# Performance work log

Hardware: AMD Instinct MI355X
Metric: run time of the kernel (lower is better)

The kernel has to match this reference:

```python
import math
import jax, jax.numpy as jnp
from jax import lax
import numpy as np

D_MODEL = 1024
BATCH = 32
SEQ = 256
DEPTH = 2
DEC_BATCH = 2
DEC_SEQ = 2048
PAST_LEN = 256

GRID_W = 64
EPS = 1e-6
H_A = 4
DK_A = 128
DV_A = 128
W_A = H_A * DV_A
CHUNK_A = 16
H_B = 4
DH_B = 64
DV_B = 2 * DH_B
W_B = H_B * DV_B
Q_BLOCK = 128
ROPE_BASE = 10000.0
G_C = 4
DG_C = 128
W_C = G_C * DG_C
N_BRANCH = 3
IN_SIZES = (H_A * DK_A, H_A * DK_A, H_A * DK_A, W_A, W_A,
            H_B * 2 * DH_B, H_B * 2 * DH_B, W_B, W_B,
            W_C, W_C, N_BRANCH * D_MODEL)
D_IN = 3 * H_A * DK_A + 2 * W_A + 4 * H_B * DH_B + 2 * W_B + 2 * W_C + N_BRANCH * D_MODEL


def rms_norm(x, g):
    xf = x.astype(jnp.float32)
    y = xf * lax.rsqrt(jnp.mean(xf * xf, axis=-1, keepdims=True) + EPS)
    return (y * g.astype(jnp.float32)).astype(x.dtype)


def rope_angles(pos):
    nf = DH_B // 4
    inv = ROPE_BASE ** (-jnp.arange(nf, dtype=jnp.float32) / nf)
    ang = pos[:, None] * inv[None, :]
    return jnp.cos(ang), jnp.sin(ang)


def axial_rope(x, rope):
    (cos_r, sin_r), (cos_c, sin_c) = rope
    half = DH_B // 2
    nf = half // 2
    xf = x.astype(jnp.float32)

    def rot(xa, cos, sin):
        cos = cos[None, :, None, None, :]
        sin = sin[None, :, None, None, :]
        x1, x2 = xa[..., :nf], xa[..., nf:]
        return jnp.concatenate([x1 * cos - x2 * sin, x1 * sin + x2 * cos], axis=-1)

    out = jnp.concatenate([rot(xf[..., :half], cos_r, sin_r),
                           rot(xf[..., half:], cos_c, sin_c)], axis=-1)
    return out.astype(x.dtype)


def hgrn2_chunked(q, k, logf, v, s0):
    B, T, H, _ = q.shape
    C = CHUNK_A
    N = T // C

    def chunks(a):
        return a.astype(jnp.float32).reshape(B, N, C, H, a.shape[-1])

    q, k, logf, v = chunks(q), chunks(k), chunks(logf), chunks(v)
    G = jnp.cumsum(logf, axis=2)
    lower = jnp.tril(jnp.ones((C, C), dtype=bool))[None, None, :, :, None, None]
    decay = jnp.exp(jnp.where(lower, G[:, :, :, None] - G[:, :, None, :], -jnp.inf))
    attn = jnp.einsum('bnthk,bnshk,bntshk->bnhts', q, k, decay)
    o_intra = jnp.einsum('bnhts,bnshv->bnthv', attn, v)
    g_end = G[:, :, -1]
    u = jnp.einsum('bnshk,bnshv->bnhkv', k * jnp.exp(g_end[:, :, None] - G), v)

    def step(s, inp):
        d_n, u_n = inp
        return d_n[..., None] * s + u_n, s

    s_fin, s_start = lax.scan(step, s0, (jnp.moveaxis(jnp.exp(g_end), 1, 0),
                                         jnp.moveaxis(u, 1, 0)))
    o_inter = jnp.einsum('bnthk,nbhkv->bnthv', q * jnp.exp(G), s_start)
    return (o_intra + o_inter).reshape(B, T, H, -1), s_fin


def diff_attention(q, k, v, lam):
    B, Tq = q.shape[0], q.shape[1]
    qb = jnp.moveaxis(q.reshape(B, Tq // Q_BLOCK, Q_BLOCK, H_B, 2, DH_B), 1, 0)

    def block(q_blk):
        s = jnp.einsum('bqhmd,bkhmd->bhmqk', q_blk, k).astype(jnp.float32)
        p = jax.nn.softmax(s, axis=-1)
        w = (p[:, :, 0] - lam * p[:, :, 1]).astype(v.dtype)
        return jnp.einsum('bhqk,bkhe->bqhe', w, v)

    o = lax.map(block, qb)
    return jnp.moveaxis(o, 0, 1).reshape(B, Tq, H_B, DV_B)


def fourier_mix(u):
    B, T, _ = u.shape
    ug = u.astype(jnp.float32).reshape(B, T, G_C, DG_C)
    f = jnp.fft.fft2(ug, axes=(1, 3), norm='ortho').real
    return f.reshape(B, T, W_C).astype(u.dtype)


def trunk_layer(x, cond, layer, lb, lw, ctx=None, rope=None):
    (ada_w, ada_b, norm_g, w_in, hgrn_g, qn_g, kn_g, lam_p, sub_g,
     w_br_a, w_br_b, w_br_c, w_out) = lw
    B, T, _ = x.shape
    mod = jax.nn.silu(cond) @ ada_w + ada_b
    shift, scale, gate = jnp.split(mod, 3, axis=-1)
    h = rms_norm(x, norm_g) * (1.0 + scale[:, None, :]) + shift[:, None, :]
    split_idx = np.cumsum(IN_SIZES)[:-1].tolist()
    qa, ffa, fba, ia, za, qb, kb, vb, zb, uc, zc, gts = jnp.split(h @ w_in, split_idx, axis=-1)

    q_a = jax.nn.silu(qa).reshape(B, T, H_A, DK_A)
    i_a = ia.reshape(B, T, H_A, DV_A)
    if ctx is None:
        s0 = jnp.zeros((B, 2, H_A, DK_A, DV_A), jnp.float32)
    else:
        s0 = ctx[2].astype(jnp.float32)
    o_dirs = []
    finals = []
    for d, fraw in enumerate((ffa, fba)):
        lbd = lb[d]
        logf = jnp.logaddexp(jnp.log(lbd), jnp.log1p(-lbd) + jax.nn.log_sigmoid(fraw.astype(jnp.float32)))
        logf = logf.reshape(B, T, H_A, DK_A)
        k_a = -jnp.expm1(logf)
        if d == 0:
            o_d, s_fin = hgrn2_chunked(q_a, k_a, logf, i_a, s0[:, 0])
        else:
            o_d, s_fin = hgrn2_chunked(q_a[:, ::-1], k_a[:, ::-1], logf[:, ::-1], i_a[:, ::-1], s0[:, 1])
            o_d = o_d[:, ::-1]
        o_dirs.append(o_d)
        finals.append(s_fin)
    o_a = rms_norm(o_dirs[0] + o_dirs[1], hgrn_g.reshape(H_A, DV_A)).astype(x.dtype)
    y_a = o_a.reshape(B, T, W_A) * jax.nn.silu(za)

    q_b = rms_norm(qb.reshape(B, T, H_B, 2, DH_B), qn_g)
    k_b = rms_norm(kb.reshape(B, T, H_B, 2, DH_B), kn_g)
    v_b = vb.reshape(B, T, H_B, DV_B)
    if ctx is None:
        k_all, v_all = k_b, v_b
    else:
        q_b = axial_rope(q_b, rope)
        k_all = jnp.concatenate([axial_rope(k_b, rope), ctx[0].astype(k_b.dtype)], axis=1)
        v_all = jnp.concatenate([v_b, ctx[1].astype(v_b.dtype)], axis=1)
    lam_init = 0.8 - 0.6 * math.exp(-0.3 * layer)
    lp = lam_p.astype(jnp.float32)
    lam = jnp.exp(jnp.sum(lp[0] * lp[1])) - jnp.exp(jnp.sum(lp[2] * lp[3])) + lam_init
    o_b = diff_attention(q_b * (DH_B ** -0.5), k_all, v_all, lam)
    y_b = (rms_norm(o_b, sub_g) * (1.0 - lam_init)).reshape(B, T, W_B) * jax.nn.silu(zb)

    y_c = fourier_mix(uc) * jax.nn.silu(zc)

    g = jax.nn.sigmoid(gts).reshape(B, T, N_BRANCH, D_MODEL)
    merged = (g[:, :, 0] * (y_a @ w_br_a) + g[:, :, 1] * (y_b @ w_br_b)
              + g[:, :, 2] * (y_c @ w_br_c))
    x_new = x + gate[:, None, :] * (merged @ w_out)
    if ctx is None:
        return x_new, k_b, v_b, jnp.stack(finals, axis=1)
    return x_new


def setup_inputs(seed: int = 0) -> dict:
    key = jax.random.key(seed)
    ks = jax.random.split(key, 21)
    f32 = jnp.float32
    n = lambda k, s: jax.random.normal(k, s, f32)
    return {
        'x_prompt': n(ks[0], (BATCH, SEQ, D_MODEL)),
        'x_sample': n(ks[1], (DEC_BATCH, DEC_SEQ, D_MODEL)),
        'c': n(ks[2], (DEC_BATCH, D_MODEL)),
        'cache_diff_k': n(ks[3], (DEC_BATCH, DEPTH, PAST_LEN, H_B, 2, DH_B)),
        'cache_diff_v': n(ks[4], (DEC_BATCH, DEPTH, PAST_LEN, H_B, DV_B)),
        'state_hgrn': 0.5 * n(ks[5], (DEC_BATCH, DEPTH, 2, H_A, DK_A, DV_A)),
        'c_ctx': n(ks[6], (D_MODEL,)),
        'ada_w': n(ks[7], (DEPTH, D_MODEL, 3 * D_MODEL)) * D_MODEL ** -0.5,
        'ada_b': 0.02 * n(ks[8], (DEPTH, 3 * D_MODEL)),
        'norm_g': 1.0 + 0.02 * n(ks[9], (DEPTH, D_MODEL)),
        'w_in': n(ks[10], (DEPTH, D_MODEL, D_IN)) * D_MODEL ** -0.5,
        'hgrn_lb': n(ks[11], (DEPTH, 2, H_A * DK_A)),
        'hgrn_norm_g': 1.0 + 0.02 * n(ks[12], (DEPTH, W_A)),
        'diff_qn_g': 1.0 + 0.02 * n(ks[13], (DEPTH, DH_B)),
        'diff_kn_g': 1.0 + 0.02 * n(ks[14], (DEPTH, DH_B)),
        'diff_lambda': 0.1 * n(ks[15], (DEPTH, 4, DH_B)),
        'diff_subln_g': 1.0 + 0.02 * n(ks[16], (DEPTH, DV_B)),
        'w_branch_a': n(ks[17], (DEPTH, W_A, D_MODEL)) * W_A ** -0.5,
        'w_branch_b': n(ks[18], (DEPTH, W_B, D_MODEL)) * W_B ** -0.5,
        'w_branch_c': n(ks[19], (DEPTH, W_C, D_MODEL)) * W_C ** -0.5,
        'w_out': n(ks[20], (DEPTH, D_MODEL, D_MODEL)) * D_MODEL ** -0.5,
    }


def reference(x_prompt, x_sample, c, cache_diff_k, cache_diff_v, state_hgrn, c_ctx,
              ada_w, ada_b, norm_g, w_in, hgrn_lb, hgrn_norm_g, diff_qn_g, diff_kn_g,
              diff_lambda, diff_subln_g, w_branch_a, w_branch_b, w_branch_c, w_out):
    lb_all = jnp.cumsum(jax.nn.softmax(hgrn_lb.astype(jnp.float32), axis=0), axis=0)
    lb_all = lb_all - lb_all[0]
    n_rows = x_sample.shape[1] // GRID_W
    pos_row = jnp.repeat(jnp.arange(n_rows, dtype=jnp.float32), GRID_W)
    pos_col = jnp.tile(jnp.arange(GRID_W, dtype=jnp.float32), n_rows)
    rope = (rope_angles(pos_row), rope_angles(pos_col))
    cond_ctx = jnp.broadcast_to(c_ctx, (x_prompt.shape[0], D_MODEL))

    xp = x_prompt
    xs = x_sample
    new_k, new_v, new_s = [], [], []
    for l in range(DEPTH):
        lw = (ada_w[l], ada_b[l], norm_g[l], w_in[l], hgrn_norm_g[l], diff_qn_g[l],
              diff_kn_g[l], diff_lambda[l], diff_subln_g[l], w_branch_a[l],
              w_branch_b[l], w_branch_c[l], w_out[l])
        xp, k_c, v_c, s_c = trunk_layer(xp, cond_ctx, l, lb_all[l], lw)
        new_k.append(k_c)
        new_v.append(v_c)
        new_s.append(s_c)
        xs = trunk_layer(xs, c, l, lb_all[l], lw,
                         ctx=(cache_diff_k[:, l], cache_diff_v[:, l], state_hgrn[:, l]),
                         rope=rope)
    new_cache_diff_k = jnp.stack(new_k, axis=1)
    new_cache_diff_v = jnp.stack(new_v, axis=1)
    new_state_hgrn = jnp.stack(new_s, axis=1)
    return (xp, xs, new_cache_diff_k, new_cache_diff_v, new_state_hgrn)
```

## Files before the change

### kernel.hip

```cpp
#include <hip/hip_runtime.h>
#include <hip/hip_cooperative_groups.h>
#include <stdint.h>
#include <cstdio>
namespace cg = cooperative_groups;

typedef unsigned short u16;
using bf16x8 = __attribute__((ext_vector_type(8))) short;
using f32x4 = __attribute__((ext_vector_type(4))) float;
#define MFMA(a, b, c) __builtin_amdgcn_mfma_f32_16x16x32_bf16(a, b, c, 0, 0, 0)

constexpr int NTOK = 12288;
constexpr int NCTX = 8192;
constexpr int LDP = 5120;
constexpr int PQA = 0, PLF = 512, PIA = 1536, PZA = 2048, PQB = 2560, PKB = 3072, PZB = 3584, PUC = 4096, PZC = 4608;
constexpr float EPSV = 1e-6f;
constexpr size_t OCK = 12582912, OCV = 20971520, OST = 29360128;

constexpr size_t OFF_WIN = 0;
constexpr size_t OFF_WBR = OFF_WIN + 8704ull * 1024 * 2;
constexpr size_t OFF_WO = OFF_WBR + 3ull * 1024 * 512 * 2;
constexpr size_t OFF_H = OFF_WO + 1024ull * 1024 * 2;
constexpr size_t OFF_PROJ = OFF_H + 12288ull * 1024 * 2;
constexpr size_t OFF_R1 = OFF_PROJ + 12288ull * LDP * 2;
constexpr size_t OFF_PTC = OFF_R1;
constexpr size_t OFF_PTL = OFF_R1 + 16384ull * 512 * 2;
constexpr size_t OFF_MRG = OFF_R1;
constexpr size_t OFF_SEGU = OFF_R1 + 25165824ull;
constexpr size_t OFF_SEGD = OFF_SEGU + 256ull * 16384 * 4;
constexpr size_t OFF_VTC = OFF_SEGD + 256ull * 128 * 4;
constexpr size_t OFF_VTL = OFF_VTC + 32ull * 4 * 128 * 256 * 2;
constexpr size_t SZ_VTL = 2ull * 4 * 128 * 2304 * 2;
constexpr size_t OFF_KC = OFF_VTL + 2 * SZ_VTL;
constexpr size_t OFF_DL = OFF_KC + 2ull * 2 * 256 * 512 * 2;
constexpr size_t OFF_DC = OFF_DL + 2048ull * 4096 * 2;
constexpr size_t OFF_B1 = OFF_DC + 256ull * 512 * 2;
constexpr size_t OFF_ROPE = OFF_B1 + 256ull * 128 * 2;
constexpr size_t OFF_MOD = OFF_ROPE + 2048ull * 32 * 8;
constexpr size_t OFF_CNT = OFF_MOD + 2ull * 3 * 3072 * 4;
constexpr size_t WS_END = OFF_CNT + 256;

constexpr int LDS_TILE = 131072 + 8192;
#define DUP_MASK 0
constexpr int LDS_BYTES = LDS_TILE + 64;

struct Params {
  const float* in[21];
  float* out;
  char* ws;
};

typedef __bf16 bf16x2_t __attribute__((ext_vector_type(2)));
typedef float f32x2_t __attribute__((ext_vector_type(2)));
__device__ __forceinline__ uint32_t pack2(float a, float b) {
  f32x2_t v = {a, b};
  bf16x2_t r = __builtin_convertvector(v, bf16x2_t);
  return __builtin_bit_cast(uint32_t, r);
}
__device__ __forceinline__ u16 f2bf(float f) { return (u16)(pack2(f, 0.f) & 0xffffu); }
__device__ __forceinline__ float bf2f(u16 h) { return __uint_as_float(((uint32_t)h) << 16); }
__device__ __forceinline__ float lo2f(uint32_t u) { return __uint_as_float(u << 16); }
__device__ __forceinline__ float hi2f(uint32_t u) { return __uint_as_float(u & 0xffff0000u); }
__device__ __forceinline__ float fexp(float x) { return __builtin_amdgcn_exp2f(x * 1.4426950408889634f); }
__device__ __forceinline__ float frcp(float x) { return __builtin_amdgcn_rcpf(x); }
__device__ __forceinline__ float flog(float x) { return __builtin_amdgcn_logf(x) * 0.6931471805599453f; }
__device__ __forceinline__ float siluf(float x) { return x * frcp(1.f + fexp(-x)); }
__device__ __forceinline__ float sigmf(float x) { return frcp(1.f + fexp(-x)); }
__device__ __forceinline__ float logf_gate(float x, float lb) {
  float xc = fmaxf(x, -80.f);
  float e = fexp(-xc);
  float omf = (1.f - lb) * e * frcp(1.f + e);
  float lf = (omf < 1e-3f) ? -omf * (1.f + 0.5f * omf) : flog(1.f - omf);
  if (lb == 0.f && x < -15.f) lf = x;
  return lf;
}
__device__ __forceinline__ float neg_expm1(float lf) {
  return (lf > -0.02f) ? -lf * (1.f + lf * (0.5f + lf * 0.16666667f)) : 1.f - fexp(lf);
}
__device__ __forceinline__ int otid() { int t = threadIdx.x; asm volatile("" : "+v"(t)); return t; }

union Frag {
  bf16x8 v;
  uint4 q;
  uint2 h[2];
  uint32_t w[4];
};

__device__ __forceinline__ int lds_byte(int r, int c) {
  int st = (r >> 4) * 2 + (c >> 5), rr = r & 15, cc = c & 31, ob = rr * 64 + cc * 2;
  return st * 1024 + (ob ^ (((ob >> 9) & 1) << 5));
}

template <int TM>
__device__ __forceinline__ void gemm_kloop(const u16* __restrict__ X, int ldx, const u16* __restrict__ Y, int ldy,
                                           int K, f32x4 (&acc)[4][TM / 32], char* lds) {
  constexpr int NX = TM / 64;
  constexpr int XT = TM / 32;
  constexpr int STAGE = TM * 128 + 32768;
  const int tid = otid(), lane = tid & 63, wid = tid >> 6, wr = wid >> 2, wc = wid & 3, fr = lane & 15, fq = lane >> 4;
#pragma unroll
  for (int a = 0; a < 4; ++a)
#pragma unroll
    for (int b = 0; b < XT; ++b) acc[a][b] = f32x4{0.f, 0.f, 0.f, 0.f};
  uint4 xr[NX], yr[4];
  const int nk = K >> 6;
  const int lrow = tid >> 3, lc8 = (tid & 7) * 8;
  const u16* xg = X + (size_t)lrow * ldx + lc8;
  const u16* yg = Y + (size_t)lrow * ldy + lc8;
  const int loff = lds_byte(lrow, lc8);
#pragma unroll
  for (int i = 0; i < NX; ++i) xr[i] = *(const uint4*)(xg + (size_t)(64 * i) * ldx);
#pragma unroll
  for (int i = 0; i < 4; ++i) yr[i] = *(const uint4*)(yg + (size_t)(64 * i) * ldy);
#pragma unroll
  for (int i = 0; i < NX; ++i) *(uint4*)(lds + loff + 8192 * i) = xr[i];
#pragma unroll
  for (int i = 0; i < 4; ++i) *(uint4*)(lds + TM * 128 + loff + 8192 * i) = yr[i];
  __syncthreads();
  for (int kt = 0; kt < nk; ++kt) {
    char* cur = lds + (kt & 1) * STAGE;
    char* nxt = lds + ((kt + 1) & 1) * STAGE;
    const bool more = (kt + 1 < nk);
    if (more) {
// ... 390 lines not shown
            const int colt = ncol0 + bj * 128 + wc * 32;
            if (seg == 6 && !lat) {
              float* o = out + OCK + ((size_t)((pm * 2 + l) * 256 + rl)) * 512 + colt + 4 * fq;
              *(float4*)o = make_float4(x[0][0], x[0][1], x[0][2], x[0][3]);
              *(float4*)(o + 16) = make_float4(x[1][0], x[1][1], x[1][2], x[1][3]);
            }
            if (lat) {
              const int t = (grow - NCTX) & 2047;
              const float2* rt = (const float2*)(ws + OFF_ROPE) + t * 32 + ((wc & 1) ? 16 : 0) + 4 * fq;
#pragma unroll
              for (int e = 0; e < 4; ++e) {
                float2 cs = rt[e];
                float x1 = x[0][e], x2 = x[1][e];
                x[0][e] = x1 * cs.x - x2 * cs.y;
                x[1][e] = x1 * cs.y + x2 * cs.x;
              }
            }
            if (seg == 5) {
#pragma unroll
              for (int n = 0; n < 2; ++n)
#pragma unroll
                for (int e = 0; e < 4; ++e) x[n][e] *= 0.125f;
            }
            u16* dp = proj + (size_t)grow * LDP + dcol0 + bj * 128 + wc * 32 + 4 * fq;
            *(uint2*)dp = make_uint2(pack2(x[0][0], x[0][1]), pack2(x[0][2], x[0][3]));
            *(uint2*)(dp + 16) = make_uint2(pack2(x[1][0], x[1][1]), pack2(x[1][2], x[1][3]));
          }
        }
      return;
    }
    const bool dosilu = (seg == 0 || seg == 4 || seg == 8 || seg == 10);
    const bool dolf = (seg == 1 || seg == 2);
    const int dir = (seg == 2) ? 1 : 0;
#pragma unroll
    for (int bj = 0; bj < 2; ++bj)
#pragma unroll
      for (int n = 0; n < 2; ++n) {
        float lbv[4];
        if (dolf) {
#pragma unroll
          for (int e = 0; e < 4; ++e) {
            int j = ncol0 + bj * 128 + wc * 32 + n * 16 + 4 * fq + e;
            lbv[e] = (l == 0) ? 0.f : sigmf(hlb[(1 * 2 + dir) * 512 + j] - hlb[(0 * 2 + dir) * 512 + j]);
          }
        }
#pragma unroll
        for (int ai = 0; ai < 2; ++ai)
#pragma unroll
          for (int m = 0; m < 4; ++m) {
            const int grow = pm * 256 + ai * 128 + wr * 64 + m * 16 + fr;
            f32x4 a4 = acc[ai][bj][m][n];
            if (dosilu) {
#pragma unroll
              for (int e = 0; e < 4; ++e) a4[e] = siluf(a4[e]);
            } else if (dolf) {
#pragma unroll
              for (int e = 0; e < 4; ++e) {
                a4[e] = logf_gate(a4[e], lbv[e]);
              }
            }
            *(uint2*)(proj + (size_t)grow * LDP + dcol0 + bj * 128 + wc * 32 + n * 16 + 4 * fq) = make_uint2(pack2(a4[0], a4[1]), pack2(a4[2], a4[3]));
          }
      }
  }
};
__device__ __forceinline__ void p2_phase(const Params& p, int l, char* lds) {
  P2Sched S; S.H = p.ws + OFF_H; S.W = p.ws + OFF_WIN; S.G = gridDim.x; S.c = blockIdx.x;
  P2Epi E; E.pin = nullptr; E.out = p.out; E.ws = p.ws; E.l = l; E.hlb = p.in[11]; E.qng = p.in[13]; E.kng = p.in[14];
  gemm_phase((LAS unsigned char*)lds, 1024, 1024, 1024, S, E);
}

struct HgrnLds {
  float tot[4][128];
  float dk[128];
  float osum[16][132];
  u16 qt[16][136];
  u16 kt[16][136];
  u16 khT[128][16];
  u16 vT[128][16];
  u16 obuf[256][136];
};

__device__ __forceinline__ void hgrn_pass(const Params& p, int l, int row0, int ntok, int h, int dir, f32x4 (&S)[8],
                                          const bool do_out, const bool second, float& gsum, HgrnLds& L) {
  const int tid = otid(), lane = tid & 63, wid = tid >> 6, c16 = lane & 15, g = lane >> 4;
  const int kk = tid & 127, tq = tid >> 7;
  const u16* proj = (const u16*)(p.ws + OFF_PROJ);
  u16* projw = (u16*)(p.ws + OFF_PROJ);
  const int nch = ntok >> 4;
  u16 lfr[4], qr[4], vr[4];
  auto ldchunk = [&](int c) {
#pragma unroll
    for (int i = 0; i < 4; ++i) {
      int s = c * 16 + 4 * tq + i;
      int tl = dir ? (ntok - 1 - s) : s;
      const u16* rp = proj + (size_t)(row0 + tl) * LDP + h * 128 + kk;
      lfr[i] = rp[PLF + dir * 512];
      vr[i] = rp[PIA];
      qr[i] = do_out ? rp[PQA] : (u16)0;
    }
  };
  ldchunk(0);
  for (int c = 0; c < nch; ++c) {
    float lf[4], G[4], qv[4];
    u16 vv[4];
#pragma unroll
    for (int i = 0; i < 4; ++i) { lf[i] = bf2f(lfr[i]); qv[i] = bf2f(qr[i]); vv[i] = vr[i]; }
    G[0] = lf[0]; G[1] = G[0] + lf[1]; G[2] = G[1] + lf[2]; G[3] = G[2] + lf[3];
    L.tot[tq][kk] = G[3];
    __syncthreads();
    if (c + 1 < nch) ldchunk(c + 1);
    float t0 = L.tot[0][kk], t1 = L.tot[1][kk], t2 = L.tot[2][kk], t3 = L.tot[3][kk];
    float off = (tq > 0 ? t0 : 0.f) + (tq > 1 ? t1 : 0.f) + (tq > 2 ? t2 : 0.f);
    float gend = t0 + t1 + t2 + t3;
    float kh[4];
#pragma unroll
    for (int i = 0; i < 4; ++i) {
      float Gi = G[i] + off;
      float kv = neg_expm1(lf[i]);
      int s = 4 * tq + i;
      if (do_out) {
        L.qt[s][kk] = f2bf(qv[i] * fexp(Gi));
        L.kt[s][kk] = f2bf(kv * fexp(-Gi));
      }
      kh[i] = kv * fexp(gend - Gi);
    }
    *(uint2*)&L.khT[kk][4 * tq] = make_uint2(pack2(kh[0], kh[1]), pack2(kh[2], kh[3]));
    *(uint2*)&L.vT[kk][4 * tq] = make_uint2((uint32_t)vv[0] | ((uint32_t)vv[1] << 16), (uint32_t)vv[2] | ((uint32_t)vv[3] << 16));
    if (tq == 0) { L.dk[kk] = fexp(gend); gsum += gend; }
    __syncthreads();
    Frag bv;
    bv.h[0] = *(const uint2*)&L.vT[16 * wid + c16][4 * g];
    bv.h[1] = make_uint2(0u, 0u);
    f32x4 o = f32x4{0.f, 0.f, 0.f, 0.f};
    if (do_out) {
      f32x4 at = f32x4{0.f, 0.f, 0.f, 0.f};
#pragma unroll
      for (int ks = 0; ks < 4; ++ks) {
        Frag a, b;
        a.q = *(const uint4*)&L.kt[c16][32 * ks + 8 * g];
        b.q = *(const uint4*)&L.qt[c16][32 * ks + 8 * g];
        at = MFMA(a.v, b.v, at);
      }
      Frag pa;
#pragma unroll
      for (int r = 0; r < 4; ++r) at[r] = (4 * g + r <= c16) ? at[r] : 0.f;
      pa.w[0] = pack2(at[0], at[1]); pa.w[1] = pack2(at[2], at[3]); pa.w[2] = 0u; pa.w[3] = 0u;
      o = MFMA(pa.v, bv.v, o);
#pragma unroll
      for (int st = 0; st < 4; ++st) {
        Frag a, b;
        a.h[0] = *(const uint2*)&L.qt[c16][32 * st + 4 * g];
        a.h[1] = *(const uint2*)&L.qt[c16][32 * st + 16 + 4 * g];
        b.w[0] = pack2(S[2 * st][0], S[2 * st][1]); b.w[1] = pack2(S[2 * st][2], S[2 * st][3]);
        b.w[2] = pack2(S[2 * st + 1][0], S[2 * st + 1][1]); b.w[3] = pack2(S[2 * st + 1][2], S[2 * st + 1][3]);
        o = MFMA(a.v, b.v, o);
      }
    }
#pragma unroll
    for (int k8 = 0; k8 < 8; ++k8) {
      float4 d = *(const float4*)&L.dk[16 * k8 + 4 * g];
      f32x4 s0 = S[k8];
      s0[0] *= d.x; s0[1] *= d.y; s0[2] *= d.z; s0[3] *= d.w;
      Frag a;
      a.h[0] = *(const uint2*)&L.khT[16 * k8 + c16][4 * g];
      a.h[1] = make_uint2(0u, 0u);
      S[k8] = MFMA(a.v, bv.v, s0);
    }
    if (do_out) {
      const int vcol = 16 * wid + c16;
      if (!second) {
#pragma unroll
        for (int r = 0; r < 4; ++r) {
          int s = c * 16 + 4 * g + r;
          int tl = dir ? (ntok - 1 - s) : s;
          L.obuf[tl][vcol] = f2bf(o[r]);
        }
      } else {
#pragma unroll
        for (int r = 0; r < 4; ++r) {
          int s = c * 16 + 4 * g + r;
          int tl = dir ? (ntok - 1 - s) : s;
          L.osum[4 * g + r][vcol] = o[r] + bf2f(L.obuf[tl][vcol]);
        }
        __syncthreads();
        {
          int sl = tid >> 5, vq = tid & 31;
          int s = c * 16 + sl;
          int tl = dir ? (ntok - 1 - s) : s;
          float4 ov = *(const float4*)&L.osum[sl][4 * vq];
          float ss = ov.x * ov.x + ov.y * ov.y + ov.z * ov.z + ov.w * ov.w;
#pragma unroll
          for (int m = 1; m <= 16; m <<= 1) ss += __shfl_xor(ss, m);
          float rinv = rsqrtf(ss * (1.f / 128.f) + EPSV);
          float4 gg = *(const float4*)(p.in[12] + l * 512 + h * 128 + 4 * vq);
          u16* rp = projw + (size_t)(row0 + tl) * LDP + h * 128 + 4 * vq;
          uint2 z = *(const uint2*)(rp + PZA);
          float y0 = ov.x * rinv * gg.x * lo2f(z.x), y1 = ov.y * rinv * gg.y * hi2f(z.x);
          float y2 = ov.z * rinv * gg.z * lo2f(z.y), y3 = ov.w * rinv * gg.w * hi2f(z.y);
          *(uint2*)(rp + PQA) = make_uint2(pack2(y0, y1), pack2(y2, y3));
        }
      }
    }
  }
  __syncthreads();
}

__device__ __forceinline__ void hgrn_load_state(const float* m, f32x4 (&S)[8]) {
  const int tid_ = otid(); const int lane = tid_ & 63, wid = tid_ >> 6, c16 = lane & 15, g = lane >> 4;
#pragma unroll
  for (int k8 = 0; k8 < 8; ++k8)
#pragma unroll
    for (int r = 0; r < 4; ++r) S[k8][r] = m[(16 * k8 + 4 * g + r) * 128 + 16 * wid + c16];
}
__device__ __forceinline__ void hgrn_store_state(float* m, const f32x4 (&S)[8]) {
  const int tid_ = otid(); const int lane = tid_ & 63, wid = tid_ >> 6, c16 = lane & 15, g = lane >> 4;
#pragma unroll
  for (int k8 = 0; k8 < 8; ++k8)
#pragma unroll
    for (int r = 0; r < 4; ++r) m[(16 * k8 + 4 * g + r) * 128 + 16 * wid + c16] = S[k8][r];
}
__device__ __forceinline__ void hgrn_advance(const float* U, const float* D, f32x4 (&S)[8]) {
  const int tid_ = otid(); const int lane = tid_ & 63, wid = tid_ >> 6, c16 = lane & 15, g = lane >> 4;
#pragma unroll
  for (int k8 = 0; k8 < 8; ++k8)
#pragma unroll
    for (int r = 0; r < 4; ++r) {
      int k = 16 * k8 + 4 * g + r;
      S[k8][r] = D[k] * S[k8][r] + U[k * 128 + 16 * wid + c16];
    }
}

__device__ __forceinline__ void hgrn_ctx_item(const Params& p, int l, int item, char* lds) {
  HgrnLds& L = *(HgrnLds*)lds;
  const int b = item >> 2, h = item & 3;
  f32x4 S[8];
  float gsum = 0.f;
#pragma unroll
  for (int i = 0; i < 8; ++i) S[i] = f32x4{0.f, 0.f, 0.f, 0.f};
  hgrn_pass(p, l, b * 256, 256, h, 0, S, true, false, gsum, L);
  hgrn_store_state(p.out + OST + ((size_t)(((b * 2 + l) * 2 + 0) * 4 + h)) * 16384, S);
#pragma unroll
  for (int i = 0; i < 8; ++i) S[i] = f32x4{0.f, 0.f, 0.f, 0.f};
  hgrn_pass(p, l, b * 256, 256, h, 1, S, true, true, gsum, L);
  hgrn_store_state(p.out + OST + ((size_t)(((b * 2 + l) * 2 + 1) * 4 + h)) * 16384, S);
}
__device__ __forceinline__ void hgrn_lat1_item(const Params& p, int l, int item, char* lds) {
  HgrnLds& L = *(HgrnLds*)lds;
  const int seg = item & 15, dir = (item >> 4) & 1, h = (item >> 5) & 3, b = item >> 7;
  f32x4 S[8];
  float gsum = 0.f;
#pragma unroll
  for (int i = 0; i < 8; ++i) S[i] = f32x4{0.f, 0.f, 0.f, 0.f};
  hgrn_pass(p, l, NCTX + b * 2048 + seg * 128, 128, h, dir, S, false, false, gsum, L);
  hgrn_store_state((float*)(p.ws + OFF_SEGU) + (size_t)item * 16384, S);
  { const int t_ = otid(); if (t_ < 128) ((float*)(p.ws + OFF_SEGD))[item * 128 + t_] = expf(gsum); }
}
__device__ __forceinline__ void hgrn_lat2_item(const Params& p, int l, int item, char* lds) {
  HgrnLds& L = *(HgrnLds*)lds;
  const int seg = item & 15, h = (item >> 4) & 3, b = item >> 6;
  const float* SU = (const float*)(p.ws + OFF_SEGU);
  const float* SD = (const float*)(p.ws + OFF_SEGD);
  f32x4 S[8];
  float gsum = 0.f;
  hgrn_load_state(p.in[5] + ((size_t)(((b * 2 + l) * 2 + 0) * 4 + h)) * 16384, S);
  for (int i = 0; i < seg; ++i) {
    int it = ((b * 4 + h) * 2 + 0) * 16 + i;
    hgrn_advance(SU + (size_t)it * 16384, SD + it * 128, S);
  }
  hgrn_pass(p, l, NCTX + b * 2048 + seg * 128, 128, h, 0, S, true, false, gsum, L);
  hgrn_load_state(p.in[5] + ((size_t)(((b * 2 + l) * 2 + 1) * 4 + h)) * 16384, S);
  for (int i = 15; i > seg; --i) {
    int it = ((b * 4 + h) * 2 + 1) * 16 + i;
    hgrn_advance(SU + (size_t)it * 16384, SD + it * 128, S);
  }
  hgrn_pass(p, l, NCTX + b * 2048 + seg * 128, 128, h, 1, S, true, true, gsum, L);
}

__device__ __forceinline__ void attn_item(const Params& p, int l, int item, const bool lat, char* lds) {
  const int tid = otid(), lane = tid & 63, wid = tid >> 6, c16 = lane & 15, g = lane >> 4;
  char* ws = p.ws;
  u16* proj = (u16*)(ws + OFF_PROJ);
  int b, h, qb, nkeys, rowbase;
  const u16* Vt; int ldv;
  if (!lat) { qb = item & 1; h = (item >> 1) & 3; b = item >> 3; nkeys = 256; rowbase = b * 256; Vt = (const u16*)(ws + OFF_VTC) + (size_t)((b * 4 + h) * 128) * 256; ldv = 256; }
  else { qb = item & 15; h = (item >> 4) & 3; b = item >> 6; nkeys = 2304; rowbase = NCTX + b * 2048; Vt = (const u16*)(ws + OFF_VTL + l * SZ_VTL) + (size_t)((b * 4 + h) * 128) * 2304; ldv = 2304; }
  const u16* Kc = (const u16*)(ws + OFF_KC) + (size_t)((l * 2 + b) * 256) * 512 + h * 128;
  u16* Ks = (u16*)lds;
  u16* Vs = Ks + 64 * 136;
  float lam_init = 0.8f - 0.6f * expf(-0.3f * (float)l);
  float lam;
  {
    const float* lp = p.in[15] + l * 256;
    float a = lp[lane] * lp[64 + lane], c = lp[128 + lane] * lp[192 + lane];
#pragma unroll
    for (int o = 32; o >= 1; o >>= 1) { a += __shfl_xor(a, o); c += __shfl_xor(c, o); }
    lam = expf(a) - expf(c) + lam_init;
  }
  const int qrow = rowbase + qb * 128 + wid * 16 + c16;
  Frag qf[2][2];
#pragma unroll
  for (int m = 0; m < 2; ++m)
#pragma unroll
    for (int ks = 0; ks < 2; ++ks) qf[m][ks].q = *(const uint4*)(proj + (size_t)qrow * LDP + PQB + h * 128 + m * 64 + ks * 32 + g * 8);
  f32x4 O[2][8];
#pragma unroll
  for (int m = 0; m < 2; ++m)
#pragma unroll
    for (int v = 0; v < 8; ++v) O[m][v] = f32x4{0.f, 0.f, 0.f, 0.f};
  float mrun[2] = {-1e30f, -1e30f}, lsum[2] = {0.f, 0.f};
  uint4 kr0, kr1, vr0, vr1;
#define ATT_LD(kt_)                                                                                           \
  {                                                                                                           \
    const int key0 = (kt_) * 64;                                                                              \
    const bool fromproj = (!lat) || (key0 < 2048);                                                            \
    {                                                                                                         \
      int q = tid; int key = q >> 4, cc = q & 15;                                                             \
      const u16* src = fromproj ? proj + (size_t)(rowbase + key0 + key) * LDP + PKB + h * 128 + cc * 8        \
                                : Kc + (size_t)(key0 - 2048 + key) * 512 + cc * 8;                            \
      kr0 = *(const uint4*)src;                                                                               \
      int v = q >> 3, c8 = q & 7;                                                                             \
      vr0 = *(const uint4*)(Vt + (size_t)v * ldv + key0 + c8 * 8);                                            \
    }                                                                                                         \
    {                                                                                                         \
      int q = tid + 512; int key = q >> 4, cc = q & 15;                                                       \
      const u16* src = fromproj ? proj + (size_t)(rowbase + key0 + key) * LDP + PKB + h * 128 + cc * 8        \
                                : Kc + (size_t)(key0 - 2048 + key) * 512 + cc * 8;                            \
      kr1 = *(const uint4*)src;                                                                               \
      int v = q >> 3, c8 = q & 7;                                                                             \
      vr1 = *(const uint4*)(Vt + (size_t)v * ldv + key0 + c8 * 8);                                            \
    }                                                                                                         \
  }
#define ATT_ST()                                                                                              \
  {                                                                                                           \
    { int q = tid; int key = q >> 4, cc = q & 15; *(uint4*)(Ks + key * 136 + cc * 8) = kr0;                   \
      int v = q >> 3, c8 = q & 7; *(uint4*)(Vs + v * 72 + c8 * 8) = vr0; }                                    \
    { int q = tid + 512; int key = q >> 4, cc = q & 15; *(uint4*)(Ks + key * 136 + cc * 8) = kr1;             \
      int v = q >> 3, c8 = q & 7; *(uint4*)(Vs + v * 72 + c8 * 8) = vr1; }                                    \
  }
  const int nkt = nkeys >> 6;
  ATT_LD(0);
  for (int kt = 0; kt < nkt; ++kt) {
    __syncthreads();
    ATT_ST();
    __syncthreads();
    if (kt + 1 < nkt) ATT_LD(kt + 1);
    Frag pf[2][2];
#pragma unroll
    for (int m = 0; m < 2; ++m) {
      f32x4 s[4];
#pragma unroll
      for (int k4 = 0; k4 < 4; ++k4) {
        s[k4] = f32x4{0.f, 0.f, 0.f, 0.f};
#pragma unroll
        for (int ks = 0; ks < 2; ++ks) {
          Frag a;
          a.q = *(const uint4*)(Ks + (16 * k4 + c16) * 136 + m * 64 + ks * 32 + g * 8);
          s[k4] = MFMA(a.v, qf[m][ks].v, s[k4]);
        }
      }
      float mx = -1e30f;
#pragma unroll
      for (int k4 = 0; k4 < 4; ++k4)
#pragma unroll
        for (int r = 0; r < 4; ++r) mx = fmaxf(mx, s[k4][r]);
      mx = fmaxf(mx, __shfl_xor(mx, 16));
      mx = fmaxf(mx, __shfl_xor(mx, 32));
      float mnew = fmaxf(mrun[m], mx);
      float alpha = fexp(mrun[m] - mnew);
      mrun[m] = mnew;
      float ps = 0.f;
#pragma unroll
      for (int k4 = 0; k4 < 4; ++k4)
#pragma unroll
        for (int r = 0; r < 4; ++r) { s[k4][r] = fexp(s[k4][r] - mnew); ps += s[k4][r]; }
      lsum[m] = lsum[m] * alpha + ps;
#pragma unroll
      for (int v = 0; v < 8; ++v) { O[m][v][0] *= alpha; O[m][v][1] *= alpha; O[m][v][2] *= alpha; O[m][v][3] *= alpha; }
#pragma unroll
      for (int sp = 0; sp < 2; ++sp) {
        pf[m][sp].w[0] = pack2(s[2 * sp][0], s[2 * sp][1]); pf[m][sp].w[1] = pack2(s[2 * sp][2], s[2 * sp][3]);
        pf[m][sp].w[2] = pack2(s[2 * sp + 1][0], s[2 * sp + 1][1]); pf[m][sp].w[3] = pack2(s[2 * sp + 1][2], s[2 * sp + 1][3]);
      }
    }
#pragma unroll
    for (int v = 0; v < 8; ++v)
#pragma unroll
      for (int sp = 0; sp < 2; ++sp) {
        Frag a;
        a.h[0] = *(const uint2*)(Vs + (16 * v + c16) * 72 + 32 * sp + 4 * g);
        a.h[1] = *(const uint2*)(Vs + (16 * v + c16) * 72 + 32 * sp + 16 + 4 * g);
        O[0][v] = MFMA(a.v, pf[0][sp].v, O[0][v]);
        O[1][v] = MFMA(a.v, pf[1][sp].v, O[1][v]);
      }
  }
  float l0 = lsum[0], l1 = lsum[1];
  l0 += __shfl_xor(l0, 16); l0 += __shfl_xor(l0, 32);
  l1 += __shfl_xor(l1, 16); l1 += __shfl_xor(l1, 32);
  const float i0 = 1.f / l0, i1 = lam / l1;
  float ss = 0.f;
#pragma unroll
  for (int v = 0; v < 8; ++v)
#pragma unroll
    for (int r = 0; r < 4; ++r) { float o = O[0][v][r] * i0 - O[1][v][r] * i1; O[0][v][r] = o; ss += o * o; }
  ss += __shfl_xor(ss, 16); ss += __shfl_xor(ss, 32);
  const float rinv = rsqrtf(ss * (1.f / 128.f) + EPSV) * (1.f - lam_init);
  u16* rp = proj + (size_t)qrow * LDP + h * 128;
#pragma unroll
  for (int v = 0; v < 8; ++v) {
    int vc = 16 * v + 4 * g;
    float4 sg = *(const float4*)(p.in[16] + l * 128 + vc);
    uint2 z = *(const uint2*)(rp + PZB + vc);
    float y0 = O[0][v][0] * rinv * sg.x * lo2f(z.x), y1 = O[0][v][1] * rinv * sg.y * hi2f(z.x);
    float y2 = O[0][v][2] * rinv * sg.z * lo2f(z.y), y3 = O[0][v][3] * rinv * sg.w * hi2f(z.y);
    *(uint2*)(rp + PQB + vc) = make_uint2(pack2(y0, y1), pack2(y2, y3));
  }
  __syncthreads();
}

__device__ __forceinline__ void f1_item(const Params& p, int item, char* lds) {
  const int tid = otid(), lane = tid & 63, wid = tid >> 6, wr = wid >> 2, wc = wid & 3, fr = lane & 15, fq = lane >> 4;
  char* ws = p.ws;
  const int jh = item & 1, gq = (item >> 1) & 3, mt = item >> 3;
  f32x4 acc[4][4];
  gemm_kloop<128>((const u16*)(ws + OFF_B1) + jh * 128 * 128, 128, (const u16*)(ws + OFF_PROJ) + (size_t)(mt * 256) * LDP + PUC + gq * 128, LDP, 128, acc, lds);
#pragma unroll
  for (int a = 0; a < 4; ++a)
#pragma unroll
    for (int b = 0; b < 4; ++b) {
      int tokl = wc * 64 + a * 16 + 4 * fq;
      int jj = wr * 64 + b * 16 + fr;
      uint2 pk = make_uint2(pack2(acc[a][b][0], acc[a][b][1]), pack2(acc[a][b][2], acc[a][b][3]));
      if (mt < 32) {
        *(uint2*)(ws + OFF_PTC + ((size_t)((mt * 4 + gq) * 128 + jj) * 512 + jh * 256 + tokl) * 2) = pk;
      } else {
        int rp = (mt - 32) * 256 + tokl; int bb = rp >> 11, t = rp & 2047;
        *(uint2*)(ws + OFF_PTL + ((size_t)((bb * 4 + gq) * 128 + jj) * 4096 + jh * 2048 + t) * 2) = pk;
      }
    }
}

struct F2Epi {
  char* ws; float scl; int rowbase_mul;
  bool lat;
  __device__ __forceinline__ void operator()(f32x4 (&acc)[2][2][4][2], const Unit& u, int wr, int wc, int fr, int fq, LAS unsigned char* lds) const {
    u16* proj = (u16*)(ws + OFF_PROJ);
#pragma unroll
    for (int ai = 0; ai < 2; ++ai)
#pragma unroll
      for (int m = 0; m < 4; ++m) {
        const int tp = u.x * 256 + ai * 128 + wr * 64 + m * 16 + fr;
#pragma unroll
        for (int bj = 0; bj < 2; ++bj)
#pragma unroll
          for (int n = 0; n < 2; ++n) {
            const int nn = u.y * 256 + bj * 128 + wc * 32 + n * 16 + 4 * fq;
            const int bb = nn >> 9, col = nn & 511;
            u16* rp = proj + (size_t)(lat ? (NCTX + bb * 2048 + tp) : (bb * 256 + tp)) * LDP;
            uint2 z = *(const uint2*)(rp + PZC + col);
            f32x4 a4 = acc[ai][bj][m][n];
            *(uint2*)(rp + PUC + col) = make_uint2(pack2(a4[0] * scl * lo2f(z.x), a4[1] * scl * hi2f(z.x)),
                                                   pack2(a4[2] * scl * lo2f(z.y), a4[3] * scl * hi2f(z.y)));
          }
      }
  }
};
__device__ __forceinline__ void f2c_item(const Params& p, int item, char* lds) {
  OneUnit S; S.u.a = p.ws + OFF_DC; S.u.b = p.ws + OFF_PTC + (size_t)item * 256 * 1024; S.u.x = 0; S.u.y = item;
  F2Epi E; E.ws = p.ws; E.scl = 0.005524271728019903f; E.lat = false; E.rowbase_mul = 0;
  gemm_phase((LAS unsigned char*)lds, 512, 512, 512, S, E);
}
__device__ __forceinline__ void f2l_item(const Params& p, int item, char* lds) {
  const int mt = item >> 2, nt = item & 3;
  OneUnit S; S.u.a = p.ws + OFF_DL + (size_t)mt * 256 * 8192; S.u.b = p.ws + OFF_PTL + (size_t)nt * 256 * 8192; S.u.x = mt; S.u.y = nt;
  F2Epi E; E.ws = p.ws; E.scl = 1.f / 512.f; E.lat = true; E.rowbase_mul = 0;
  gemm_phase((LAS unsigned char*)lds, 4096, 4096, 4096, S, E);
}

struct P5GateEpi {
  uint2* gs;
  __device__ __forceinline__ void operator()(f32x4 (&acc)[2][2][4][2], const Unit& u, int wr, int wc, int fr, int fq, LAS unsigned char* lds) const {
    const int tid = wr * 256 + wc * 64 + fq * 16 + fr;
#pragma unroll
    for (int ai = 0; ai < 2; ++ai)
#pragma unroll
      for (int bj = 0; bj < 2; ++bj)
#pragma unroll
        for (int m = 0; m < 4; ++m)
#pragma unroll
          for (int n = 0; n < 2; ++n) {
            f32x4 a4 = acc[ai][bj][m][n];
            gs[(((ai * 2 + bj) * 4 + m) * 2 + n) * 512 + tid] = make_uint2(pack2(sigmf(a4[0]), sigmf(a4[1])), pack2(sigmf(a4[2]), sigmf(a4[3])));
          }
  }
};
struct P5BranchEpi {
  const uint2* gs; u16* mg; int j;
  __device__ __forceinline__ void operator()(f32x4 (&acc)[2][2][4][2], const Unit& u, int wr, int wc, int fr, int fq, LAS unsigned char* lds) const {
    const int tid = wr * 256 + wc * 64 + fq * 16 + fr;
#pragma unroll
    for (int ai = 0; ai < 2; ++ai)
#pragma unroll
      for (int m = 0; m < 4; ++m) {
        const int row = u.x * 256 + ai * 128 + wr * 64 + m * 16 + fr;
#pragma unroll
        for (int bj = 0; bj < 2; ++bj)
#pragma unroll
          for (int n = 0; n < 2; ++n) {
            const int col = u.y * 256 + bj * 128 + wc * 32 + n * 16 + 4 * fq;
            uint2 gv = gs[(((ai * 2 + bj) * 4 + m) * 2 + n) * 512 + tid];
            u16* dp = mg + (size_t)row * 1024 + col;
            f32x4 a4 = acc[ai][bj][m][n];
            float t0 = lo2f(gv.x) * a4[0], t1 = hi2f(gv.x) * a4[1], t2 = lo2f(gv.y) * a4[2], t3 = hi2f(gv.y) * a4[3];
            if (j > 0) { uint2 pv = *(const uint2*)dp; t0 += lo2f(pv.x); t1 += hi2f(pv.x); t2 += lo2f(pv.y); t3 += hi2f(pv.y); }
            *(uint2*)dp = make_uint2(pack2(t0, t1), pack2(t2, t3));
          }
      }
  }
};
__device__ __forceinline__ void p5_tile(const Params& p, int tile, char* lds) {
  char* ws = p.ws;
  const int pm = tile >> 2, pn = tile & 3;
  uint2* gs = (uint2*)(ws + OFF_SEGU) + (size_t)tile * (32 * 512);
#pragma unroll 1
  for (int j = 0; j < 3; ++j) {
    {
      OneUnit S; S.u.a = ws + OFF_H + (size_t)pm * 256 * 2048; S.u.b = ws + OFF_WIN + (size_t)(5632 + j * 1024 + pn * 256) * 2048; S.u.x = pm; S.u.y = pn;
      P5GateEpi E; E.gs = gs;
      gemm_phase((LAS unsigned char*)lds, 1024, 1024, 1024, S, E);
    }
    {
      const int yc = (j == 0) ? PQA : ((j == 1) ? PQB : PUC);
      OneUnit S; S.u.a = ws + OFF_PROJ + ((size_t)pm * 256 * LDP + yc) * 2; S.u.b = ws + OFF_WBR + ((size_t)j * 1024 * 512 + (size_t)pn * 256 * 512) * 2; S.u.x = pm; S.u.y = pn;
      P5BranchEpi E; E.gs = gs; E.mg = (u16*)(ws + OFF_MRG); E.j = j;
      gemm_phase((LAS unsigned char*)lds, LDP, 512, 512, S, E);
    }
  }
}

struct P6Epi {
  const float* xp0; const float* xs0; float* outp; const float* modp; int l;
  __device__ __forceinline__ void operator()(f32x4 (&acc)[2][2][4][2], const Unit& u, int wr, int wc, int fr, int fq, LAS unsigned char* lds) const {
    const int m0 = u.x * 256;
#pragma unroll
    for (int ai = 0; ai < 2; ++ai)
#pragma unroll
      for (int m = 0; m < 4; ++m) {
        const int r = m0 + ai * 128 + wr * 64 + m * 16 + fr;
        const float* x = (l == 0) ? ((m0 < NCTX) ? xp0 + (size_t)r * 1024 : xs0 + (size_t)(r - NCTX) * 1024) : outp + (size_t)r * 1024;
        const int ci = (m0 < NCTX) ? 0 : 1 + ((r - NCTX) >> 11);
#pragma unroll
        for (int bj = 0; bj < 2; ++bj)
#pragma unroll
          for (int n = 0; n < 2; ++n) {
            const int col = u.y * 256 + bj * 128 + wc * 32 + n * 16 + 4 * fq;
            float4 gt = *(const float4*)(modp + (l * 3 + ci) * 3072 + 2048 + col);
            float4 xv = *(const float4*)(x + col);
            f32x4 a4 = acc[ai][bj][m][n];
            *(float4*)(outp + (size_t)r * 1024 + col) = make_float4(xv.x + gt.x * a4[0], xv.y + gt.y * a4[1], xv.z + gt.z * a4[2], xv.w + gt.w * a4[3]);
          }
      }
  }
};
__device__ __forceinline__ void p6_tile(const Params& p, int l, int tile, char* lds) {
  char* ws = p.ws;
  const int pm = tile >> 2, pn = tile & 3;
  OneUnit S; S.u.a = ws + OFF_MRG + (size_t)pm * 256 * 2048; S.u.b = ws + OFF_WO + (size_t)pn * 256 * 2048; S.u.x = pm; S.u.y = pn;
  P6Epi E; E.xp0 = p.in[0]; E.xs0 = p.in[1]; E.outp = p.out; E.modp = (const float*)(ws + OFF_MOD); E.l = l;
  gemm_phase((LAS unsigned char*)lds, 1024, 1024, 1024, S, E);
}

#define PARGS const float* a0, const float* a1, const float* a2, const float* a3, const float* a4, const float* a5, const float* a6, \
  const float* a7, const float* a8, const float* a9, const float* a10, const float* a11, const float* a12, const float* a13, \
  const float* a14, const float* a15, const float* a16, const float* a17, const float* a18, const float* a19, const float* a20, \
  float* aout, char* aws
#define PFILL Params p; p.in[0]=a0;p.in[1]=a1;p.in[2]=a2;p.in[3]=a3;p.in[4]=a4;p.in[5]=a5;p.in[6]=a6;p.in[7]=a7;p.in[8]=a8;p.in[9]=a9;p.in[10]=a10; \
  p.in[11]=a11;p.in[12]=a12;p.in[13]=a13;p.in[14]=a14;p.in[15]=a15;p.in[16]=a16;p.in[17]=a17;p.in[18]=a18;p.in[19]=a19;p.in[20]=a20;p.out=aout;p.ws=aws;
__global__ void __launch_bounds__(512) fwd_megakernel(PARGS) {
  PFILL
  extern __shared__ __attribute__((aligned(16))) char lds[];
  volatile int& s_item = *(volatile int*)(lds + LDS_TILE);
  cg::grid_group grid = cg::this_grid();
  const int bid = blockIdx.x, G = gridDim.x, tid = threadIdx.x;
  int* cnt = (int*)(p.ws + OFF_CNT);
  if (bid == 0 && tid < 64) cnt[tid] = 0;
  for (int rep = 0; rep < ((DUP_MASK & 1) ? 2 : 1); ++rep) {
  for (int it = bid; it < P0_ITEMS; it += G) p0_item(p, it, lds);
  grid.sync();
  }
  for (int l = 0; l < 2; ++l) {
    for (int rep = 0; rep < ((DUP_MASK & 2) ? 2 : 1); ++rep) {
    for (int it = bid; it < P1_ITEMS; it += G) p1_item(p, l, it, lds);
    grid.sync();
    }
    for (int rep = 0; rep < ((DUP_MASK & 4) ? 2 : 1); ++rep) {
    p2_phase(p, l, lds);
    grid.sync();
    }
    for (;;) {
      __syncthreads();
      if (tid == 0) s_item = atomicAdd(&cnt[l * 2 + 0], 1);
      __syncthreads();
      int it = s_item;
      if (it >= 128 + 384 + 256 + 256) break;
      if (it < 128) hgrn_ctx_item(p, l, it, lds);
      else if (it < 512) f1_item(p, it - 128, lds);
      else if (it < 768) hgrn_lat1_item(p, l, it - 512, lds);
      else attn_item(p, l, it - 768, false, lds);
    }
    grid.sync();
    for (;;) {
      __syncthreads();
      if (tid == 0) s_item = atomicAdd(&cnt[l * 2 + 1], 1);
      __syncthreads();
      int it = s_item;
      if (it >= 32 + 128 + 128 + 64) break;
      if (it < 32) f2l_item(p, it, lds);
      else if (it < 160) attn_item(p, l, it - 32, true, lds);
      else if (it < 288) hgrn_lat2_item(p, l, it - 160, lds);
      else f2c_item(p, it - 288, lds);
    }
    grid.sync();
    for (int rep = 0; rep < ((DUP_MASK & 8) ? 2 : 1); ++rep) {
    for (int it = bid; it < 192; it += G) p5_tile(p, it, lds);
    grid.sync();
    }
    for (int it = bid; it < 192; it += G) p6_tile(p, l, it, lds);
    grid.sync();
  }
}

extern "C" void kernel_launch(void* const* d_in, const int* in_sizes, int n_in,
                              void* d_out, int out_size, void* d_ws, size_t ws_size,
                              hipStream_t stream) {
  static int grid_blocks = 0;
  if (!grid_blocks) {
    int dev = 0, cus = 0;
    (void)hipGetDevice(&dev);
    (void)hipDeviceGetAttribute(&cus, hipDeviceAttributeMultiprocessorCount, dev);
    if (hipFuncSetAttribute((const void*)fwd_megakernel, hipFuncAttributeMaxDynamicSharedMemorySize, LDS_BYTES) != hipSuccess)
      fprintf(stderr, "hipFuncSetAttribute failed\n");
    grid_blocks = cus > 0 ? cus : 256;
    if (ws_size < WS_END) fprintf(stderr, "workspace too small: %zu < %zu\n", ws_size, (size_t)WS_END);
  }
  const void* ins[21];
  for (int i = 0; i < 21; ++i) ins[i] = d_in[i];
  void* outp = d_out; void* wsp = d_ws;
  void* args[23];
  for (int i = 0; i < 21; ++i) args[i] = (void*)&ins[i];
  args[21] = (void*)&outp; args[22] = (void*)&wsp;
  hipError_t e = hipLaunchCooperativeKernel((void*)fwd_megakernel, dim3(grid_blocks), dim3(512), args, LDS_BYTES, stream);
  if (e != hipSuccess) fprintf(stderr, "cooperative launch failed: %s (grid %d)\n", hipGetErrorString(e), grid_blocks);
}
```

Before: 1.962 ms.

## Replace cooperative grid.sync with hierarchical per-XCD atomic barrier

Swaps the grid-wide cooperative-groups barriers inside the layer loop for a custom two-level barrier. Blocks first count arrivals per XCD, then one leader per XCD meets at a top-level counter, with generation counters, sleep-based spinning and a timeout escape. The counters are now zeroed by a host memset before launch instead of inside the kernel. It also adds dry-run duplication hooks, controlled by DUP_MASK bits and off by default, for timing single phases. The aim is to cut barrier latency and cross-die atomic traffic, at the risk of subtle memory-ordering bugs and a timeout path that can silently break synchronisation.

```diff
diff --git a/kernel.hip b/kernel.hip
--- a/kernel.hip
+++ b/kernel.hip
@@ -37,7 +37,8 @@
 constexpr size_t OFF_ROPE = OFF_B1 + 256ull * 128 * 2;
 constexpr size_t OFF_MOD = OFF_ROPE + 2048ull * 32 * 8;
 constexpr size_t OFF_CNT = OFF_MOD + 2ull * 3 * 3072 * 4;
-constexpr size_t WS_END = OFF_CNT + 256;
+constexpr size_t OFF_BAR = OFF_CNT + 256;
+constexpr size_t WS_END = OFF_BAR + 3456 * 4;
 
 constexpr int LDS_TILE = 131072 + 8192;
 #define DUP_MASK 0
@@ -594,7 +595,7 @@
 };
 
 __device__ __forceinline__ void hgrn_pass(const Params& p, int l, int row0, int ntok, int h, int dir, f32x4 (&S)[8],
-                                          const bool do_out, const bool second, float& gsum, HgrnLds& L) {
+                                          const bool do_out, const bool second, float& gsum, HgrnLds& L, const bool dry = false) {
   const int tid = otid(), lane = tid & 63, wid = tid >> 6, c16 = lane & 15, g = lane >> 4;
   const int kk = tid & 127, tq = tid >> 7;
   const u16* proj = (const u16*)(p.ws + OFF_PROJ);
@@ -710,7 +711,7 @@
           uint2 z = *(const uint2*)(rp + PZA);
           float y0 = ov.x * rinv * gg.x * lo2f(z.x), y1 = ov.y * rinv * gg.y * hi2f(z.x);
           float y2 = ov.z * rinv * gg.z * lo2f(z.y), y3 = ov.w * rinv * gg.w * hi2f(z.y);
-          *(uint2*)(rp + PQA) = make_uint2(pack2(y0, y1), pack2(y2, y3));
+          if (!dry) *(uint2*)(rp + PQA) = make_uint2(pack2(y0, y1), pack2(y2, y3));
         }
       }
     }
@@ -743,19 +744,19 @@
     }
 }
 
-__device__ __forceinline__ void hgrn_ctx_item(const Params& p, int l, int item, char* lds) {
+__device__ __forceinline__ void hgrn_ctx_item(const Params& p, int l, int item, char* lds, const bool dry = false) {
   HgrnLds& L = *(HgrnLds*)lds;
   const int b = item >> 2, h = item & 3;
   f32x4 S[8];
   float gsum = 0.f;
 #pragma unroll
   for (int i = 0; i < 8; ++i) S[i] = f32x4{0.f, 0.f, 0.f, 0.f};
-  hgrn_pass(p, l, b * 256, 256, h, 0, S, true, false, gsum, L);
-  hgrn_store_state(p.out + OST + ((size_t)(((b * 2 + l) * 2 + 0) * 4 + h)) * 16384, S);
+  hgrn_pass(p, l, b * 256, 256, h, 0, S, true, false, gsum, L, dry);
+  if (!dry) hgrn_store_state(p.out + OST + ((size_t)(((b * 2 + l) * 2 + 0) * 4 + h)) * 16384, S);
 #pragma unroll
   for (int i = 0; i < 8; ++i) S[i] = f32x4{0.f, 0.f, 0.f, 0.f};
-  hgrn_pass(p, l, b * 256, 256, h, 1, S, true, true, gsum, L);
-  hgrn_store_state(p.out + OST + ((size_t)(((b * 2 + l) * 2 + 1) * 4 + h)) * 16384, S);
+  hgrn_pass(p, l, b * 256, 256, h, 1, S, true, true, gsum, L, dry);
+  if (!dry) hgrn_store_state(p.out + OST + ((size_t)(((b * 2 + l) * 2 + 1) * 4 + h)) * 16384, S);
 }
 __device__ __forceinline__ void hgrn_lat1_item(const Params& p, int l, int item, char* lds) {
   HgrnLds& L = *(HgrnLds*)lds;
@@ -768,7 +769,7 @@
   hgrn_store_state((float*)(p.ws + OFF_SEGU) + (size_t)item * 16384, S);
   { const int t_ = otid(); if (t_ < 128) ((float*)(p.ws + OFF_SEGD))[item * 128 + t_] = expf(gsum); }
 }
-__device__ __forceinline__ void hgrn_lat2_item(const Params& p, int l, int item, char* lds) {
+__device__ __forceinline__ void hgrn_lat2_item(const Params& p, int l, int item, char* lds, const bool dry = false) {
   HgrnLds& L = *(HgrnLds*)lds;
   const int seg = item & 15, h = (item >> 4) & 3, b = item >> 6;
   const float* SU = (const float*)(p.ws + OFF_SEGU);
@@ -780,16 +781,16 @@
     int it = ((b * 4 + h) * 2 + 0) * 16 + i;
     hgrn_advance(SU + (size_t)it * 16384, SD + it * 128, S);
   }
-  hgrn_pass(p, l, NCTX + b * 2048 + seg * 128, 128, h, 0, S, true, false, gsum, L);
+  hgrn_pass(p, l, NCTX + b * 2048 + seg * 128, 128, h, 0, S, true, false, gsum, L, dry);
   hgrn_load_state(p.in[5] + ((size_t)(((b * 2 + l) * 2 + 1) * 4 + h)) * 16384, S);
   for (int i = 15; i > seg; --i) {
     int it = ((b * 4 + h) * 2 + 1) * 16 + i;
     hgrn_advance(SU + (size_t)it * 16384, SD + it * 128, S);
   }
-  hgrn_pass(p, l, NCTX + b * 2048 + seg * 128, 128, h, 1, S, true, true, gsum, L);
-}
-
-__device__ __forceinline__ void attn_item(const Params& p, int l, int item, const bool lat, char* lds) {
+  hgrn_pass(p, l, NCTX + b * 2048 + seg * 128, 128, h, 1, S, true, true, gsum, L, dry);
+}
+
+__device__ __forceinline__ void attn_item(const Params& p, int l, int item, const bool lat, char* lds, const bool dry = false) {
   const int tid = otid(), lane = tid & 63, wid = tid >> 6, c16 = lane & 15, g = lane >> 4;
   char* ws = p.ws;
   u16* proj = (u16*)(ws + OFF_PROJ);
@@ -925,7 +926,7 @@
     uint2 z = *(const uint2*)(rp + PZB + vc);
     float y0 = O[0][v][0] * rinv * sg.x * lo2f(z.x), y1 = O[0][v][1] * rinv * sg.y * hi2f(z.x);
     float y2 = O[0][v][2] * rinv * sg.z * lo2f(z.y), y3 = O[0][v][3] * rinv * sg.w * hi2f(z.y);
-    *(uint2*)(rp + PQB + vc) = make_uint2(pack2(y0, y1), pack2(y2, y3));
+    if (!dry) *(uint2*)(rp + PQB + vc) = make_uint2(pack2(y0, y1), pack2(y2, y3));
   }
   __syncthreads();
 }
@@ -1080,6 +1081,67 @@
   OneUnit S; S.u.a = ws + OFF_MRG + (size_t)pm * 256 * 2048; S.u.b = ws + OFF_WO + (size_t)pn * 256 * 2048; S.u.x = pm; S.u.y = pn;
   P6Epi E; E.xp0 = p.in[0]; E.xs0 = p.in[1]; E.outp = p.out; E.modp = (const float*)(ws + OFF_MOD); E.l = l;
   gemm_phase((LAS unsigned char*)lds, 1024, 1024, 1024, S, E);
+}
+
+#define XB_TMO      128
+#define XB_XCNT(j)  (256  + 64 * (j))
+#define XB_XSUB(j)  (1280 + 64 * (j))
+#define XB_XGEN(j)  (2304 + 64 * (j))
+#define XB_TOP      3328
+#define XB_TOPGEN   3392
+#define XCD_BAR_WORDS 3456
+#define XB_SPIN_CAP (1u << 18)
+struct XcdBarrier { unsigned* bar; unsigned x; volatile LAS unsigned* st; };
+__device__ __forceinline__ unsigned xb_ld(unsigned* p) { return __hip_atomic_load(p, __ATOMIC_RELAXED, __HIP_MEMORY_SCOPE_AGENT); }
+__device__ __forceinline__ unsigned xb_add(unsigned* p, unsigned v) { return __hip_atomic_fetch_add(p, v, __ATOMIC_RELAXED, __HIP_MEMORY_SCOPE_AGENT); }
+__device__ __forceinline__ unsigned xb_xcc_id() { return (unsigned)__builtin_amdgcn_s_getreg((3 << 11) | 20) & 0xFu; }
+#define XB_SPIN(cond, bar) do { unsigned _sp = 0; while (cond) { __builtin_amdgcn_s_sleep(1); \
+    if ((++_sp & 255u) == 0u) { if (xb_ld(&(bar)[XB_TMO])) break; if (_sp > XB_SPIN_CAP) { atomicAdd(&(bar)[XB_TMO], 1u); break; } } } } while (0)
+__device__ __forceinline__ XcdBarrier xcd_barrier_post(unsigned* bar, volatile LAS unsigned* st) {
+  XcdBarrier b; b.bar = bar; b.x = xb_xcc_id(); b.st = st;
+  if (threadIdx.x == 0) (void)xb_add(&bar[XB_XCNT(b.x)], 1u);
+  return b;
+}
+__device__ __forceinline__ void xcd_barrier_complete(unsigned* bar, unsigned x, unsigned& nloc, unsigned& nx) {
+  const unsigned G = gridDim.x * gridDim.y * gridDim.z;
+  unsigned sum, cnt, mine, sp = 0u;
+  for (;;) {
+    sum = 0u; cnt = 0u; mine = 0u;
+#pragma unroll
+    for (unsigned j = 0; j < 16; ++j) { const unsigned c = xb_ld(&bar[XB_XCNT(j)]); sum += c; cnt += (c > 0u) ? 1u : 0u; mine = (j == x) ? c : mine; }
+    if (sum == G) break;
+    __builtin_amdgcn_s_sleep(1);
+    if ((++sp & 255u) == 0u) { if (xb_ld(&bar[XB_TMO])) break; if (sp > XB_SPIN_CAP) { atomicAdd(&bar[XB_TMO], 1u); break; } }
+  }
+  nloc = mine > 0u ? mine : 1u; nx = cnt > 0u ? cnt : 1u;
+}
+__device__ __forceinline__ void xcd_barrier(const XcdBarrier& b) {
+  asm volatile("s_waitcnt vmcnt(0)" ::: "memory");
+  __syncthreads();
+  if (threadIdx.x == 0) {
+    unsigned* bar = b.bar;
+    __builtin_amdgcn_s_waitcnt(0);
+    unsigned nloc = b.st[0], nx = b.st[1];
+    if (nloc == 0u) { xcd_barrier_complete(bar, b.x, nloc, nx); b.st[0] = nloc; b.st[1] = nx; }
+    const unsigned old = xb_add(&bar[XB_XSUB(b.x)], 1u);
+    const unsigned gen = old / nloc;
+    if (old + 1u == (gen + 1u) * nloc) {
+      __builtin_amdgcn_fence(__ATOMIC_RELEASE, "agent");
+      asm volatile("s_waitcnt vmcnt(0)" ::: "memory");
+      const unsigned og = xb_add(&bar[XB_TOP], 1u);
+      const unsigned tg = og / nx;
+      if (og + 1u == (tg + 1u) * nx) xb_add(&bar[XB_TOPGEN], 1u);
+      else XB_SPIN(xb_ld(&bar[XB_TOPGEN]) == tg, bar);
+      __builtin_amdgcn_fence(__ATOMIC_ACQUIRE, "agent");
+      xb_add(&bar[XB_XGEN(b.x)], 1u);
+      asm volatile("s_waitcnt vmcnt(0)" ::: "memory");
+    } else {
+      XB_SPIN(xb_ld(&bar[XB_XGEN(b.x)]) == gen, bar);
+      __builtin_amdgcn_fence(__ATOMIC_ACQUIRE, "agent");
+      asm volatile("s_waitcnt vmcnt(0)" ::: "memory");
+    }
+  }
+  __syncthreads();
 }
 
 #define PARGS const float* a0, const float* a1, const float* a2, const float* a3, const float* a4, const float* a5, const float* a6, \
@@ -1095,7 +1157,10 @@
   cg::grid_group grid = cg::this_grid();
   const int bid = blockIdx.x, G = gridDim.x, tid = threadIdx.x;
   int* cnt = (int*)(p.ws + OFF_CNT);
-  if (bid == 0 && tid < 64) cnt[tid] = 0;
+  volatile LAS unsigned* bst = (volatile LAS unsigned*)(LAS unsigned char*)(lds + LDS_TILE + 16);
+  if (tid < 2) bst[tid] = 0u;
+  __syncthreads();
+  const XcdBarrier xb = xcd_barrier_post((unsigned*)(p.ws + OFF_BAR), bst);
   for (int rep = 0; rep < ((DUP_MASK & 1) ? 2 : 1); ++rep) {
   for (int it = bid; it < P0_ITEMS; it += G) p0_item(p, it, lds);
   grid.sync();
@@ -1103,42 +1168,50 @@
   for (int l = 0; l < 2; ++l) {
     for (int rep = 0; rep < ((DUP_MASK & 2) ? 2 : 1); ++rep) {
     for (int it = bid; it < P1_ITEMS; it += G) p1_item(p, l, it, lds);
-    grid.sync();
+    xcd_barrier(xb);
     }
     for (int rep = 0; rep < ((DUP_MASK & 4) ? 2 : 1); ++rep) {
     p2_phase(p, l, lds);
-    grid.sync();
+    xcd_barrier(xb);
     }
     for (;;) {
       __syncthreads();
       if (tid == 0) s_item = atomicAdd(&cnt[l * 2 + 0], 1);
       __syncthreads();
       int it = s_item;
-      if (it >= 128 + 384 + 256 + 256) break;
+      constexpr int D3 = (DUP_MASK & 16) ? 128 : 0;
+      if (it >= D3 + 128 + 384 + 256 + 256) break;
+      if (it < D3) { hgrn_ctx_item(p, l, it, lds, true); continue; }
+      it -= D3;
       if (it < 128) hgrn_ctx_item(p, l, it, lds);
       else if (it < 512) f1_item(p, it - 128, lds);
       else if (it < 768) hgrn_lat1_item(p, l, it - 512, lds);
       else attn_item(p, l, it - 768, false, lds);
     }
-    grid.sync();
+    xcd_barrier(xb);
     for (;;) {
       __syncthreads();
       if (tid == 0) s_item = atomicAdd(&cnt[l * 2 + 1], 1);
       __syncthreads();
       int it = s_item;
-      if (it >= 32 + 128 + 128 + 64) break;
+      constexpr int D4a = (DUP_MASK & 32) ? 128 : 0, D4b = (DUP_MASK & 64) ? 128 : 0;
+      if (it >= D4a + D4b + 32 + 128 + 128 + 64) break;
+      if (it < D4a) { attn_item(p, l, it, true, lds, true); continue; }
+      it -= D4a;
+      if (it < D4b) { hgrn_lat2_item(p, l, it, lds, true); continue; }
+      it -= D4b;
       if (it < 32) f2l_item(p, it, lds);
       else if (it < 160) attn_item(p, l, it - 32, true, lds);
       else if (it < 288) hgrn_lat2_item(p, l, it - 160, lds);
       else f2c_item(p, it - 288, lds);
     }
-    grid.sync();
+    xcd_barrier(xb);
     for (int rep = 0; rep < ((DUP_MASK & 8) ? 2 : 1); ++rep) {
     for (int it = bid; it < 192; it += G) p5_tile(p, it, lds);
-    grid.sync();
+    xcd_barrier(xb);
     }
     for (int it = bid; it < 192; it += G) p6_tile(p, l, it, lds);
-    grid.sync();
+    xcd_barrier(xb);
   }
 }
 
@@ -1161,6 +1234,7 @@
   void* args[23];
   for (int i = 0; i < 21; ++i) args[i] = (void*)&ins[i];
   args[21] = (void*)&outp; args[22] = (void*)&wsp;
+  (void)hipMemsetAsync((char*)d_ws + OFF_CNT, 0, 256 + 3456 * 4, stream);
   hipError_t e = hipLaunchCooperativeKernel((void*)fwd_megakernel, dim3(grid_blocks), dim3(512), args, LDS_BYTES, stream);
   if (e != hipSuccess) fprintf(stderr, "cooperative launch failed: %s (grid %d)\n", hipGetErrorString(e), grid_blocks);
 }
```

After: 1.700 ms. -13.4%, faster.
